# Kernel optimization log

Measured on AMD Instinct MI355X. Metric: run time of the kernel, lower is better.

## Reference

```python
import math
import jax, jax.numpy as jnp
from jax import lax

D_MODEL = 1024
BATCH = 8
SEQ = 2048
DEPTH = 4

GRID_W = 64
CTX_LEN = 256
BLOCK = 128
N_MIXERS = 4
ROPE_BASE = 10000.0
NORM_EPS = 1e-6
LN_EPS = 1e-5
NEG_INF = -1e30
ADA_SCALE = 0.5
WIN_HEADS = 16
WIN_KV_HEADS = 4
WIN_HD = 64
WINDOW = 128
AXG_HEADS = 8
AXG_KV_HEADS = 2
AXG_HD = 128
MLA_HEADS = 16
MLA_Q_LORA = 384
MLA_KV_LORA = 256
MLA_NOPE = 64
MLA_ROPE = 32
MLA_V = 64
DIFF_HEADS = 8
DIFF_HD = 64
N_EXPERTS = 32
TOP_K = 4
EXPERT_FF = 1024
SWIGLU_ALPHA = 1.702
SWIGLU_LIMIT = 7.0
DN_ALPHA = (2 * DEPTH) ** 0.25
DN_BETA = (8 * DEPTH) ** -0.25
N_WIN = (DEPTH + 3) // 4
N_AXG = (DEPTH + 2) // 4
N_MLA = (DEPTH + 1) // 4
N_DIFF = DEPTH // 4


def _layernorm(x, g, b):
    xf = x.astype(jnp.float32)
    mu = jnp.mean(xf, axis=-1, keepdims=True)
    var = jnp.mean(jnp.square(xf - mu), axis=-1, keepdims=True)
    return ((xf - mu) * lax.rsqrt(var + LN_EPS)).astype(x.dtype) * g + b


def _rmsnorm(x, g):
    xf = x.astype(jnp.float32)
    return (xf * lax.rsqrt(jnp.mean(xf * xf, axis=-1, keepdims=True) + NORM_EPS)).astype(x.dtype) * g


def _axial_rope(row, col, dr):
    nf = dr // 4
    inv = ROPE_BASE ** (-jnp.arange(nf, dtype=jnp.float32) / nf)
    ang = jnp.stack([row[:, None] * inv, col[:, None] * inv], axis=1)
    return jnp.cos(ang), jnp.sin(ang)


def _apply_rope(x, tab):
    cos, sin = tab
    nf = x.shape[-1] // 4
    xr = x.reshape(*x.shape[:-1], 2, 2, nf)
    x1, x2 = xr[..., 0, :], xr[..., 1, :]
    shape = (cos.shape[0],) + (1,) * (x.ndim - 3) + cos.shape[1:]
    c = cos.reshape(shape).astype(x.dtype)
    s = sin.reshape(shape).astype(x.dtype)
    return jnp.stack([x1 * c - x2 * s, x1 * s + x2 * c], axis=-2).reshape(x.shape)


def _probs(q, k, scale, mask=None, sink=None):
    s = jnp.einsum('...qhgd,...khd->...hgqk', q, k).astype(jnp.float32) * scale
    if mask is not None:
        s = jnp.where(mask, s, NEG_INF)
    if sink is not None:
        col = jnp.broadcast_to(sink.astype(jnp.float32)[:, :, None, None], s.shape[:-1] + (1,))
        return jax.nn.softmax(jnp.concatenate([s, col], axis=-1), axis=-1)[..., :-1]
    return jax.nn.softmax(s, axis=-1)


def _attend_out(p, v):
    return jnp.einsum('...hgqk,...khd->...qhgd', p.astype(v.dtype), v)


def _sweep(fn, q):
    b_, s_ = q.shape[:2]
    nb = s_ // BLOCK
    qb = jnp.moveaxis(q.reshape(b_, nb, BLOCK, *q.shape[2:]), 1, 0)
    out = lax.map(fn, (jnp.arange(nb), qb))
    return jnp.moveaxis(out, 0, 1).reshape(b_, s_, *out.shape[3:])


def _window_mixer(h, hc, wqkv, bqkv, sink, wo, bo, rope, ctx_out):
    b_, s_, _ = h.shape
    g_ = WIN_HEADS // WIN_KV_HEADS
    nq, nk = WIN_HEADS * WIN_HD, WIN_KV_HEADS * WIN_HD

    def proj(t):
        qkv = t @ wqkv + bqkv
        q = qkv[..., :nq].reshape(*t.shape[:2], WIN_KV_HEADS, g_, WIN_HD)
        k = qkv[..., nq:nq + nk].reshape(*t.shape[:2], WIN_KV_HEADS, WIN_HD)
        v = qkv[..., nq + nk:].reshape(*t.shape[:2], WIN_KV_HEADS, WIN_HD)
        return q, k, v

    q, k, v = proj(h)
    qc, kc, vc = proj(hc)
    q, k = _apply_rope(q, rope), _apply_rope(k, rope)
    scale = WIN_HD ** -0.5
    sink_g = sink.reshape(WIN_KV_HEADS, g_)
    band = BLOCK + 2 * WINDOW
    pad = ((0, 0), (WINDOW, WINDOW), (0, 0), (0, 0))
    kp, vp = jnp.pad(k, pad), jnp.pad(v, pad)
    kj = jnp.arange(band)[None, :]
    in_window = jnp.abs(jnp.arange(BLOCK)[:, None] + WINDOW - kj) <= WINDOW
    ctx_valid = jnp.ones((BLOCK, hc.shape[1]), dtype=bool)

    def block(args):
        idx, qb = args
        start = idx * BLOCK
        kb = lax.dynamic_slice_in_dim(kp, start, band, axis=1)
        vb = lax.dynamic_slice_in_dim(vp, start, band, axis=1)
        kpos = start - WINDOW + kj
        valid = in_window & (kpos >= 0) & (kpos < s_)
        mask = jnp.concatenate([ctx_valid, valid], axis=1)
        p = _probs(qb, jnp.concatenate([kc, kb], axis=1), scale, mask, sink_g)
        return _attend_out(p, jnp.concatenate([vc, vb], axis=1))

    y = _sweep(block, q).reshape(b_, s_, nq) @ wo + bo
    yc = None
    if ctx_out:
        oc = _attend_out(_probs(qc, kc, scale, sink=sink_g), vc)
        yc = oc.reshape(*hc.shape[:2], nq) @ wo + bo
    return y, yc


def _axial_gqa_mixer(h, hc, wqkv, q_norm, k_norm, wo, rope, ctx_out):
    b_, s_, _ = h.shape
    g_ = AXG_HEADS // AXG_KV_HEADS
    nq, nk = AXG_HEADS * AXG_HD, AXG_KV_HEADS * AXG_HD

    def proj(t):
        qkv = t @ wqkv
        q = qkv[..., :nq].reshape(*t.shape[:2], AXG_KV_HEADS, g_, AXG_HD)
        k = qkv[..., nq:nq + nk].reshape(*t.shape[:2], AXG_KV_HEADS, AXG_HD)
        v = qkv[..., nq + nk:].reshape(*t.shape[:2], AXG_KV_HEADS, AXG_HD)
        return _rmsnorm(q, q_norm), _rmsnorm(k, k_norm), v

    q, k, v = proj(h)
    qc, kc, vc = proj(hc)
    q, k = _apply_rope(q, rope), _apply_rope(k, rope)
    scale = AXG_HD ** -0.5
    k_all = jnp.concatenate([kc, k], axis=1)
    v_all = jnp.concatenate([vc, v], axis=1)
    y = _sweep(lambda a: _attend_out(_probs(a[1], k_all, scale), v_all), q).reshape(b_, s_, nq) @ wo
    yc = None
    if ctx_out:
        yc = _attend_out(_probs(qc, kc, scale), vc).reshape(*hc.shape[:2], nq) @ wo
    return y, yc


def _mla_mixer(h, hc, wq_a, q_norm, wq_b, wkv_a, kv_norm, wkv_b, wo, rope, ctx_out):
    b_, s_, _ = h.shape

    def proj(t, rope_tab):
        cq = _rmsnorm(t @ wq_a, q_norm)
        q = (cq @ wq_b).reshape(*t.shape[:2], MLA_HEADS, MLA_NOPE + MLA_ROPE)
        q_nope, q_pe = q[..., :MLA_NOPE], q[..., MLA_NOPE:]
        kv_a = t @ wkv_a
        ckv = _rmsnorm(kv_a[..., :MLA_KV_LORA], kv_norm)
        k_pe = kv_a[..., None, MLA_KV_LORA:]
        kv = (ckv @ wkv_b).reshape(*t.shape[:2], MLA_HEADS, MLA_NOPE + MLA_V)
        k_nope, v = kv[..., :MLA_NOPE], kv[..., MLA_NOPE:]
        if rope_tab is not None:
            q_pe, k_pe = _apply_rope(q_pe, rope_tab), _apply_rope(k_pe, rope_tab)
        q = jnp.concatenate([q_nope, q_pe], axis=-1)[:, :, :, None, :]
        k = jnp.concatenate([k_nope, jnp.broadcast_to(k_pe, k_nope.shape[:-1] + (MLA_ROPE,))], axis=-1)
        return q, k, v

    q, k, v = proj(h, rope)
    qc, kc, vc = proj(hc, None)
    scale = (MLA_NOPE + MLA_ROPE) ** -0.5
    k_all = jnp.concatenate([kc, k], axis=1)
    v_all = jnp.concatenate([vc, v], axis=1)
    nv = MLA_HEADS * MLA_V
    y = _sweep(lambda a: _attend_out(_probs(a[1], k_all, scale), v_all), q).reshape(b_, s_, nv) @ wo
    yc = None
    if ctx_out:
        yc = _attend_out(_probs(qc, kc, scale), vc).reshape(*hc.shape[:2], nv) @ wo
    return y, yc


def _diff_mixer(h, hc, wqkv, lam_p, subln, wo, rope, lambda_init, ctx_out):
    b_, s_, _ = h.shape
    nq = DIFF_HEADS * 2 * DIFF_HD

    def proj(t, rope_tab):
        qkv = t @ wqkv
        q = qkv[..., :nq].reshape(*t.shape[:2], 2 * DIFF_HEADS, DIFF_HD)
        k = qkv[..., nq:2 * nq].reshape(*t.shape[:2], 2 * DIFF_HEADS, DIFF_HD)
        v = qkv[..., 2 * nq:].reshape(*t.shape[:2], DIFF_HEADS, 2 * DIFF_HD)
        if rope_tab is not None:
            q, k = _apply_rope(q, rope_tab), _apply_rope(k, rope_tab)
        return q[..., None, :], k, v

    q, k, v = proj(h, rope)
    qc, kc, vc = proj(hc, None)
    lp = lam_p.astype(jnp.float32)
    lam = jnp.exp(jnp.sum(lp[0] * lp[1])) - jnp.exp(jnp.sum(lp[2] * lp[3])) + lambda_init
    scale = DIFF_HD ** -0.5

    def attend(qb, k_all, v_all):
        p = _probs(qb, k_all, scale)
        p = p.reshape(*p.shape[:-4], DIFF_HEADS, 2, *p.shape[-2:])
        pd = p[..., 0, :, :] - lam * p[..., 1, :, :]
        o = jnp.einsum('...hqk,...khd->...qhd', pd.astype(v_all.dtype), v_all)
        return _rmsnorm(o, subln) * (1.0 - lambda_init)

    k_all = jnp.concatenate([kc, k], axis=1)
    v_all = jnp.concatenate([vc, v], axis=1)
    y = _sweep(lambda a: attend(a[1], k_all, v_all), q).reshape(b_, s_, nq) @ wo
    yc = None
    if ctx_out:
        yc = attend(qc, kc, vc).reshape(*hc.shape[:2], nq) @ wo
    return y, yc


def _clamped_swiglu(u):
    g = jnp.minimum(u[..., ::2], SWIGLU_LIMIT)
    lin = jnp.clip(u[..., 1::2], -SWIGLU_LIMIT, SWIGLU_LIMIT)
    return g * jax.nn.sigmoid(SWIGLU_ALPHA * g) * (lin + 1.0)


def _moe(t, rw, rb, w_in, b_in, w_out, b_out):
    logits = (t @ rw).astype(jnp.float32) + rb.astype(jnp.float32)
    top_v, top_i = lax.top_k(logits, TOP_K)
    gates = jax.nn.softmax(top_v, axis=-1)
    combine = jnp.einsum('tk,tke->te', gates, jax.nn.one_hot(top_i, N_EXPERTS, dtype=jnp.float32)).astype(t.dtype)
    out = jnp.zeros_like(t)
    for e in range(N_EXPERTS):
        u = t @ w_in[e] + b_in[e]
        out = out + combine[:, e:e + 1] * (_clamped_swiglu(u) @ w_out[e] + b_out[e])
    return out


def setup_inputs(seed: int = 0) -> dict:
    key = jax.random.key(seed)
    keys = iter(jax.random.split(key, 64))
    f32 = jnp.float32
    D = D_MODEL

    def nrm(shape, std):
        return jax.random.normal(next(keys), shape, f32) * std

    def gain(shape):
        return 1.0 + nrm(shape, 0.02)

    def vscale(n_qk, n_v):
        return jnp.concatenate([jnp.ones((n_qk,), f32), jnp.full((n_v,), DN_BETA, f32)])

    win_qk = (WIN_HEADS + WIN_KV_HEADS) * WIN_HD
    win_v = WIN_KV_HEADS * WIN_HD
    axg_qk = (AXG_HEADS + AXG_KV_HEADS) * AXG_HD
    axg_v = AXG_KV_HEADS * AXG_HD
# ... rest of the reference not shown
```

## Files before the change

kernel.hip:

```cpp
#include <hip/hip_runtime.h>
#include <cstdio>
#include <cstdint>

#ifndef MK_PER_PHASE
#define MK_PER_PHASE 0
#endif

#ifndef PROBE_DOUBLE
#define PROBE_DOUBLE 0
#endif
#define PREP(bit) for (int rep_ = 0; rep_ < 1 + ((PROBE_DOUBLE >> (bit)) & 1); ++rep_)
#define DI __device__ __forceinline__
#define GAS __attribute__((address_space(1)))
#define LAS __attribute__((address_space(3)))
typedef unsigned short bf16_t;
typedef short bf16x8 __attribute__((ext_vector_type(8)));
typedef float f32x2 __attribute__((ext_vector_type(2)));
typedef float f32x4 __attribute__((ext_vector_type(4)));
typedef float f32x16 __attribute__((ext_vector_type(16)));
typedef unsigned u32x2 __attribute__((ext_vector_type(2)));
typedef unsigned u32x4 __attribute__((ext_vector_type(4)));
typedef __bf16 bfv2 __attribute__((ext_vector_type(2)));

DI unsigned pk2(float lo, float hi) { f32x2 v = {lo, hi}; return __builtin_bit_cast(unsigned, __builtin_convertvector(v, bfv2)); }
DI float bf_lo(unsigned w) { return __uint_as_float(w << 16); }
DI float bf_hi(unsigned w) { return __uint_as_float(w & 0xffff0000u); }
DI float bf2f(bf16_t h) { return __uint_as_float((unsigned)h << 16); }
DI bf16_t f2bf(float f) { return (bf16_t)(pk2(f, 0.f) & 0xffffu); }
DI float shx(float v, int m, int lane) { return __int_as_float(__builtin_amdgcn_ds_bpermute((lane ^ m) << 2, __float_as_int(v))); }
DI float wave_sum(float v, int lane) {
#pragma unroll
    for (int o = 1; o < 64; o <<= 1) v += shx(v, o, lane);
    return v;
}

constexpr int NB = 8, SEQ = 2048, CTXL = 256, DM = 1024, DEPTH = 4;
constexpr int NCTX = NB * CTXL;
constexpr int NT = NCTX + NB * SEQ;
constexpr int NKEY = CTXL + SEQ;
constexpr int NEXP = 32, FF = 1024, CAP = NT;
constexpr int MAXT = 320;
constexpr float DN_ALPHA = 1.681792830507429f;
constexpr float LN_EPS = 1e-5f, NORM_EPS = 1e-6f;
constexpr float LOG2E = 1.4426950408889634f;

constexpr size_t MiB = 1u << 20;
constexpr size_t WS_CTL = 0, CTL_BYTES = 1 * MiB;
constexpr size_t WS_MOD = 1 * MiB;
constexpr size_t WS_ROPE = 2 * MiB;
constexpr size_t WS_WSMALL = 4 * MiB;
constexpr size_t OFF_WQKV0 = 0, OFF_WO0 = 3 * MiB, OFF_WQKV1 = 5 * MiB, OFF_WO1 = 8 * MiB, OFF_WA = 10 * MiB, OFF_WQB = 12 * MiB,
                 OFF_WKVB = 14 * MiB, OFF_WO2 = 15 * MiB, OFF_WQKV3 = 17 * MiB, OFF_WO3 = 23 * MiB;
constexpr size_t WS_WIN = 32 * MiB;
constexpr size_t WS_WOUT = WS_WIN + 512 * MiB;
constexpr size_t WS_X = WS_WOUT + 256 * MiB;
constexpr size_t WS_H = WS_X + 72 * MiB;
constexpr size_t WS_RAW = WS_H + 36 * MiB;
constexpr size_t WS_CQ = WS_RAW + 108 * MiB;
constexpr size_t WS_CKV = WS_CQ + 14 * MiB;
constexpr size_t WS_KPE = WS_CKV + 9 * MiB;
constexpr size_t WS_Q2 = WS_KPE + 2 * MiB;
constexpr size_t WS_KV2 = WS_Q2 + 54 * MiB;
constexpr size_t WS_KF = WS_KV2 + 72 * MiB;
constexpr size_t WS_VT = WS_KF + 54 * MiB;
constexpr size_t WS_O = WS_VT + 36 * MiB;
constexpr size_t WS_Y = WS_O + 36 * MiB;
constexpr size_t WS_LIST = WS_Y + 72 * MiB;
constexpr size_t WS_GATE = WS_LIST + 3 * MiB;
constexpr size_t WS_POS = WS_GATE + 1 * MiB;
constexpr size_t WS_GS = WS_POS + 1 * MiB;
constexpr size_t WS_HS = WS_GS + 1 * MiB;
constexpr size_t WS_ACT = WS_HS + 160 * MiB;
constexpr size_t WS_YS = WS_ACT + 160 * MiB;
constexpr size_t WS_HLO = WS_YS + 160 * MiB;
constexpr size_t WS_RWT = WS_HLO + 36 * MiB;
constexpr size_t WS_END = WS_RWT + 1 * MiB;
constexpr int CW_CNT = 64;
constexpr int CW_BAR = 4096;

constexpr int RT16 = 0, RT32 = RT16 + 2 * 2048 * 2 * 16, RT8 = RT32 + 2 * 2048 * 2 * 32, RT_END = RT8 + 2 * 2048 * 2 * 8;

constexpr int RING_BYTES = 131072;
constexpr int MISC_OFF = RING_BYTES;
constexpr int LDS_BYTES = 147456;
constexpr int MW_TP = 64, MW_CP = 128, MW_TEXP = 192, MW_PTR = 512, MW_CN = 600, MW_IDX = 1024;

namespace pg8 {
constexpr int BM = 256, BK = 64, HALF = 128, HTB = HALF * BK * 2, STAGE_BYTES = 8 * HTB;
__host__ __device__ __forceinline__ int lds_byte(int r, int c) { const int st = (r >> 4) * 2 + (c >> 5), rr = r & 15, cc = c & 31, ob = rr * 64 + cc * 2; return st * 1024 + (ob ^ (((ob >> 9) & 1) << 5)); }
__host__ __device__ __forceinline__ void stage_rc(int b, int& R, int& C) { const int st = b / 1024, sb = b % 1024, swz = sb ^ (((sb >> 9) & 1) << 5); R = (st >> 1) * 16 + swz / 64; C = (st & 1) * 32 + (swz % 64) / 2; }
__host__ __device__ __forceinline__ int perm32(int rho) { const int n = rho >> 4, i = rho & 15; return 8 * (i >> 2) + 4 * n + (i & 3); }

struct Unit { unsigned ao, bo; int r0, c0, aux; unsigned io; int nvalid; };
typedef __amdgpu_buffer_rsrc_t rsrc_t;
DI rsrc_t make_rsrc(const void* base) { return __builtin_amdgcn_make_buffer_rsrc((void*)base, 0, 0x7fffffff, 0x00020000); }

template <bool GATHER, class Epi, class Sched>
// ... 256 lines not shown
            const unsigned tg = og / nx;
            if (og + 1u == (tg + 1u) * nx) xb_add(&bar[XB_TOPGEN], 1u);
            else XB_SPIN(xb_ld(&bar[XB_TOPGEN]) == tg, bar);
            __builtin_amdgcn_fence(__ATOMIC_ACQUIRE, "agent");
            xb_add(&bar[XB_XGEN(b.x)], 1u);
            asm volatile("s_waitcnt vmcnt(0)" ::: "memory");
        } else {
            XB_SPIN(xb_ld(&bar[XB_XGEN(b.x)]) == gen, bar);
            __builtin_amdgcn_fence(__ATOMIC_ACQUIRE, "agent");
            asm volatile("s_waitcnt vmcnt(0)" ::: "memory");
        }
    }
    __syncthreads();
}

struct Args { const float* in[36]; float* out; unsigned char* ws; int ph_lo, ph_hi; };
enum { I_X = 0, I_C, I_CTX, I_CCTX, I_ADAW, I_ADAB, I_LN1G, I_LN1B, I_LN2G, I_LN2B, I_WIN_WQKV, I_WIN_BQKV, I_WIN_SINK, I_WIN_WO, I_WIN_BO,
       I_AXG_WQKV, I_AXG_QN, I_AXG_KN, I_AXG_WO, I_MLA_WQA, I_MLA_QN, I_MLA_WQB, I_MLA_WKVA, I_MLA_KVN, I_MLA_WKVB, I_MLA_WO,
       I_DIFF_WQKV, I_DIFF_LAM, I_DIFF_SUBLN, I_DIFF_WO, I_RW, I_RB, I_WIN, I_BIN, I_WOUT, I_BOUT };

struct Ctx {
    LAS unsigned char* lds; volatile LAS unsigned* misc; unsigned char* ws; int tid, lane, wave, vcu, G;
};
extern __shared__ __attribute__((aligned(16))) unsigned char lds_raw[];
DI Ctx make_ctx(unsigned char* ws, int wave_s) {
    int bx = blockIdx.x, G = gridDim.x;
    asm volatile("" : "+s"(bx), "+s"(G), "+s"(wave_s)); asm volatile("" : "+s"(ws));
    unsigned z = 0u; asm volatile("" : "+v"(z));
    const int tid = wave_s * 64 + (int)__builtin_amdgcn_mbcnt_hi(~0u, __builtin_amdgcn_mbcnt_lo(~0u, z));
    Ctx C; C.lds = (LAS unsigned char*)lds_raw; C.misc = (volatile LAS unsigned*)(C.lds + MISC_OFF); C.ws = ws;
    C.tid = tid; C.lane = tid & 63; C.wave = wave_s;
    C.G = G; C.vcu = (G % 8 == 0) ? (bx % 8) * (G / 8) + bx / 8 : bx;
    return C;
}
DI const float* inp(const Ctx& C, int i) {
    const unsigned lo = __builtin_amdgcn_readfirstlane(C.misc[MW_PTR + 2 * i]), hi = __builtin_amdgcn_readfirstlane(C.misc[MW_PTR + 2 * i + 1]);
    return (const float*)(((unsigned long long)hi << 32) | lo);
}
DI int modidx(int row) { return row < NCTX ? 8 : ((row - NCTX) >> 11); }
DI const float* modp(const Ctx& C, int l, int m, int part) { return (const float*)(C.ws + WS_MOD) + ((size_t)(l * 9 + m) * 6 + part) * DM; }

DI void sincos_acc(float ang, float& s, float& c) {
    const double x = (double)ang; const int q = (int)__builtin_rint(x * 0.6366197723675814); const double rd = x - (double)q * 1.5707963267948966;
    const float r = (float)rd, r2 = r * r;
    const float sp = r + r * r2 * (-1.6666654611e-1f + r2 * (8.3321608736e-3f + r2 * (-1.9515295891e-4f)));
    const float cp = 1.0f - 0.5f * r2 + r2 * r2 * (4.166664568298827e-2f + r2 * (-1.388731625493765e-3f + r2 * 2.443315711809948e-5f));
    switch (q & 3) { case 0: s = sp; c = cp; break; case 1: s = cp; c = -sp; break; case 2: s = -sp; c = -cp; break; default: s = -cp; c = sp; break; }
}
DI void cvt_item(const float* src, int N, bf16_t* dst, int Kd, int row_off, int k0, int n0, int lane) {
    const int n = n0 + lane; const bool valid = n < N;
    const float* sp = src + (size_t)k0 * N + (valid ? n : 0);
    float v[64];
#pragma unroll
    for (int i = 0; i < 64; ++i) v[i] = sp[(size_t)i * N];
    if (valid) {
        bf16_t* dp = dst + (size_t)(row_off + n) * Kd + k0;
#pragma unroll
        for (int j = 0; j < 8; ++j) { u32x4 w; w.x = pk2(v[8 * j], v[8 * j + 1]); w.y = pk2(v[8 * j + 2], v[8 * j + 3]); w.z = pk2(v[8 * j + 4], v[8 * j + 5]); w.w = pk2(v[8 * j + 6], v[8 * j + 7]);
            *(u32x4*)(dp + 8 * j) = w; }
    }
}
DI bool cvt_mat(int& r, const float* src, int K, int N, bf16_t* dst, int row_off, int lane) {
    const int nb = (N + 63) >> 6, items = (K >> 6) * nb;
    if (r < items) { const int kb = r / nb, nbk = r - kb * nb; cvt_item(src, N, dst, K, row_off, kb * 64, nbk * 64, lane); return true; }
    r -= items; return false;
}
DI void phase_prologue(int wave_s, unsigned char* ws0) {
    const Ctx C = make_ctx(ws0, wave_s); unsigned char* ws = C.ws;
    if (C.vcu < 384) {
        LAS float* sv = (LAS float*)C.lds; LAS float* part = sv + 9 * 1024;
        for (int i = C.tid; i < 9 * 1024; i += 512) { const int m = i >> 10, k = i & 1023; const float c = m < 8 ? inp(C, I_C)[m * 1024 + k] : inp(C, I_CCTX)[k]; sv[i] = c / (1.0f + expf(-c)); }
        __syncthreads();
        for (int it = C.vcu; it < 384; it += C.G) {
            const int l = it / 96, cg = it - l * 96;
            const float* w = inp(C, I_ADAW) + (size_t)l * 1024 * 6144 + cg * 64 + C.lane;
            float acc[9];
#pragma unroll
            for (int m = 0; m < 9; ++m) acc[m] = 0.f;
#pragma unroll 32
            for (int kk = 0; kk < 128; ++kk) { const int k = C.wave * 128 + kk; const float wv = w[(size_t)k * 6144];
#pragma unroll
                for (int m = 0; m < 9; ++m) acc[m] += sv[m * 1024 + k] * wv; }
#pragma unroll
            for (int m = 0; m < 9; ++m) part[(C.wave * 9 + m) * 64 + C.lane] = acc[m];
            __syncthreads();
            for (int i = C.tid; i < 576; i += 512) { const int m = i >> 6, j = i & 63; float s = 0.f;
#pragma unroll
                for (int w8 = 0; w8 < 8; ++w8) s += part[(w8 * 9 + m) * 64 + j];
                const int col = cg * 64 + j; ((float*)(ws + WS_MOD))[(size_t)(l * 9 + m) * 6144 + col] = s + inp(C, I_ADAB)[l * 6144 + col]; }
            __syncthreads();
        }
    }
    {
        float* rt = (float*)(ws + WS_ROPE);
        const int total = 2048 * 2 * (16 + 32 + 8);
        for (int i = C.vcu * 512 + C.tid; i < total; i += C.G * 512) {
            int nf, base, idx = i;
            if (idx < 2048 * 2 * 16) { nf = 16; base = RT16; } else if ((idx -= 2048 * 2 * 16) < 2048 * 2 * 32) { nf = 32; base = RT32; } else { idx -= 2048 * 2 * 32; nf = 8; base = RT8; }
            const int f = idx % nf, half = (idx / nf) & 1, pos = idx / (2 * nf);
            const float pv = (float)(half == 0 ? (pos >> 6) : (pos & 63));
            const float inv = exp2f(-((float)f / (float)nf) * 13.287712379549449f);
            const float ang = pv * inv; float s, c; sincos_acc(ang, s, c);
            rt[base + idx] = c; rt[base + 2048 * 2 * nf + idx] = s;
        }
    }
    {
        bf16_t* wsm = (bf16_t*)(ws + WS_WSMALL);
// ... 182 lines not shown

template <int DQK, int DV, bool DIFF, bool WIN>
DI void attn_unit(const Ctx& C, const AttnP& P, int b, int hsel, int qt, bool ctxq) {
    constexpr int KH = DIFF ? 2 : 1, KS = DQK * 2 + 16, VS = 136, KBYTES = KH * 64 * KS, BUFB = KBYTES + DV * VS;
    constexpr int KCH = DQK / 8, NKC = KH * 64 * KCH, NKL = (NKC + 511) / 512, NVC = DV * 8, NVL = NVC / 512;
    constexpr int QROWS = DIFF ? 128 : 256, NKS = DQK / 16, NDV = DV / 32;
    static_assert(2 * BUFB <= RING_BYTES, "attention LDS");
    const int tid = C.tid, lane = C.lane, wave = C.wave, r = lane & 31, h = lane >> 5;
    const int wg = DIFF ? (wave >> 2) : 0, wrow = (DIFF ? (wave & 3) : wave) * 32;
    const int hq = DIFF ? 2 * hsel + wg : hsel, hk0 = DIFF ? 2 * hsel : hsel / P.G, hv = DIFF ? hsel : hsel / P.G;
    const int qrow0 = ctxq ? b * CTXL : NCTX + b * SEQ + qt * QROWS;
    int t_lo = 0, t_hi = 0;
    if (!ctxq) { if (WIN) { t_lo = 4 * qt - 2; if (t_lo < 0) t_lo = 0; t_hi = 4 * qt + 6; if (t_hi > 32) t_hi = 32; } else { t_lo = 0; t_hi = 32; } }
    const int ntile = 4 + (t_hi - t_lo);
    LAS unsigned char* lds = C.lds;
    bf16x8 qf[NKS];
    { const bf16_t* qptr = P.Q + (size_t)(qrow0 + wrow + r) * P.qp + hq * DQK + 8 * h;
#pragma unroll
      for (int ks = 0; ks < NKS; ++ks) qf[ks] = *(const bf16x8*)(qptr + ks * 16); }
    u32x4 kreg[NKL], vreg[NVL];
    const bf16_t* vbase = P.Vt + (size_t)(b * P.HV + hv) * DV * NKEY;
#define ATT_LOAD(j) do { const int _j = (j); const int krow0 = _j < 4 ? b * CTXL + _j * 64 : NCTX + b * SEQ + (t_lo + _j - 4) * 64; const int vkey0 = _j < 4 ? _j * 64 : CTXL + (t_lo + _j - 4) * 64; \
        _Pragma("unroll") for (int i = 0; i < NKL; ++i) { const int c = tid + i * 512; if (NKC % 512 == 0 || c < NKC) { const int kh = c / (64 * KCH), rem = c - kh * (64 * KCH), key = rem / KCH, dc = rem - key * KCH; \
            kreg[i] = *(const u32x4*)(P.K + (size_t)(krow0 + key) * P.kp + (hk0 + kh) * DQK + dc * 8); } } \
        _Pragma("unroll") for (int i = 0; i < NVL; ++i) { const int c = tid + i * 512; const int dv = c >> 3, kc = c & 7; vreg[i] = *(const u32x4*)(vbase + (size_t)dv * NKEY + vkey0 + kc * 8); } } while (0)
#define ATT_WRITE(buf) do { LAS unsigned char* _b = lds + (buf) * BUFB; \
        _Pragma("unroll") for (int i = 0; i < NKL; ++i) { const int c = tid + i * 512; if (NKC % 512 == 0 || c < NKC) { const int kh = c / (64 * KCH), rem = c - kh * (64 * KCH), key = rem / KCH, dc = rem - key * KCH; \
            *(LAS u32x4*)(_b + kh * 64 * KS + key * KS + dc * 16) = kreg[i]; } } \
        _Pragma("unroll") for (int i = 0; i < NVL; ++i) { const int c = tid + i * 512; const int dv = c >> 3, kc = c & 7; LAS unsigned char* d = _b + KBYTES + dv * VS + kc * 16; \
            *(LAS u32x2*)d = (u32x2){vreg[i].x, vreg[i].y}; *(LAS u32x2*)(d + 8) = (u32x2){vreg[i].z, vreg[i].w}; } } while (0)
    f32x16 o[NDV];
#pragma unroll
    for (int d = 0; d < NDV; ++d)
#pragma unroll
        for (int i = 0; i < 16; ++i) o[d][i] = 0.f;
    float m_run = -INFINITY, l_run = 0.f;
    const int qpos = qt * QROWS + wrow + r;
    __syncthreads();
    ATT_LOAD(0); ATT_WRITE(0);
    __syncthreads();
    for (int j = 0; j < ntile; ++j) {
        const int cur = j & 1;
        const LAS unsigned char* kb_ = lds + cur * BUFB + wg * 64 * KS + r * KS + 16 * h;
        const LAS unsigned char* vb_ = lds + cur * BUFB + KBYTES + r * VS + 8 * h;
        f32x16 s0, s1;
#pragma unroll
        for (int i = 0; i < 16; ++i) { s0[i] = 0.f; s1[i] = 0.f; }
#pragma unroll
        for (int ks = 0; ks < NKS; ++ks) {
            const bf16x8 a0 = *(const LAS bf16x8*)(kb_ + ks * 32), a1 = *(const LAS bf16x8*)(kb_ + 32 * KS + ks * 32);
            s0 = __builtin_amdgcn_mfma_f32_32x32x16_bf16(a0, qf[ks], s0, 0, 0, 0);
            s1 = __builtin_amdgcn_mfma_f32_32x32x16_bf16(a1, qf[ks], s1, 0, 0, 0);
        }
        float mx = -INFINITY;
#pragma unroll
        for (int i = 0; i < 16; ++i) { s0[i] *= P.cscale; s1[i] *= P.cscale; }
        if (WIN) { if (!ctxq && j >= 4) { const int kp0 = (t_lo + j - 4) * 64;
#pragma unroll
            for (int i = 0; i < 16; ++i) { const int k0 = kp0 + crow(i, h), d0 = qpos - k0, d1 = d0 - 32;
                if (d0 > 128 || d0 < -128) s0[i] = -INFINITY; if (d1 > 128 || d1 < -128) s1[i] = -INFINITY; } } }
#pragma unroll
        for (int i = 0; i < 16; ++i) mx = fmaxf(mx, fmaxf(s0[i], s1[i]));
        mx = fmaxf(mx, shx(mx, 32, lane));
        const float m_new = fmaxf(m_run, mx);
        const float alpha = __builtin_amdgcn_exp2f(m_run - m_new);
        float rs = 0.f;
#pragma unroll
        for (int i = 0; i < 16; ++i) { s0[i] = __builtin_amdgcn_exp2f(s0[i] - m_new); s1[i] = __builtin_amdgcn_exp2f(s1[i] - m_new); rs += s0[i] + s1[i]; }
        rs += shx(rs, 32, lane);
        l_run = l_run * alpha + rs; m_run = m_new;
        if (!__all(alpha == 1.0f)) {
#pragma unroll
            for (int d = 0; d < NDV; ++d)
#pragma unroll
                for (int i = 0; i < 16; ++i) o[d][i] *= alpha;
        }
        if (j + 1 < ntile) ATT_LOAD(j + 1);
        bf16x8 pf[2][2];
#pragma unroll
        for (int s = 0; s < 2; ++s) {
            u32x4 w0, w1;
            w0.x = pk2(s0[8 * s + 0], s0[8 * s + 1]); w0.y = pk2(s0[8 * s + 2], s0[8 * s + 3]); w0.z = pk2(s0[8 * s + 4], s0[8 * s + 5]); w0.w = pk2(s0[8 * s + 6], s0[8 * s + 7]);
            w1.x = pk2(s1[8 * s + 0], s1[8 * s + 1]); w1.y = pk2(s1[8 * s + 2], s1[8 * s + 3]); w1.z = pk2(s1[8 * s + 4], s1[8 * s + 5]); w1.w = pk2(s1[8 * s + 6], s1[8 * s + 7]);
            pf[0][s] = __builtin_bit_cast(bf16x8, w0); pf[1][s] = __builtin_bit_cast(bf16x8, w1);
        }
#pragma unroll
        for (int d = 0; d < NDV; ++d)
#pragma unroll
            for (int kb = 0; kb < 2; ++kb)
#pragma unroll
                for (int s = 0; s < 2; ++s) {
                    const LAS unsigned char* vp = vb_ + d * 32 * VS + kb * 64 + s * 32;
                    const u32x2 lo = *(const LAS u32x2*)vp, hi = *(const LAS u32x2*)(vp + 16);
                    const u32x4 vv = {lo.x, lo.y, hi.x, hi.y};
                    o[d] = __builtin_amdgcn_mfma_f32_32x32x16_bf16(__builtin_bit_cast(bf16x8, vv), pf[kb][s], o[d], 0, 0, 0);
                }
        if (j + 1 < ntile) ATT_WRITE(cur ^ 1);
        __syncthreads();
    }
#undef ATT_LOAD
#undef ATT_WRITE
    float lfin = l_run, fsc = 1.0f;
    if (WIN) { const float sk = P.sink[hq] * LOG2E; const float m2 = fmaxf(m_run, sk); fsc = __builtin_amdgcn_exp2f(m_run - m2); lfin = l_run * fsc + __builtin_amdgcn_exp2f(sk - m2); }
    const float inv = fsc / lfin;
    bf16_t* orow = P.O + (size_t)(qrow0 + wrow + r) * DM;
    if (!DIFF) {
#pragma unroll
        for (int d = 0; d < NDV; ++d)
#pragma unroll
            for (int g = 0; g < 4; ++g) { u32x2 w; w.x = pk2(o[d][4 * g] * inv, o[d][4 * g + 1] * inv); w.y = pk2(o[d][4 * g + 2] * inv, o[d][4 * g + 3] * inv);
                *(u32x2*)(orow + hq * DV + d * 32 + 8 * g + 4 * h) = w; }
    } else {
        LAS float* o2 = (LAS float*)lds;
        if (wg == 1) {
#pragma unroll
            for (int d = 0; d < NDV; ++d)
#pragma unroll
                for (int g = 0; g < 4; ++g) *(LAS f32x4*)(o2 + (wrow + r) * 132 + d * 32 + 8 * g + 4 * h) = (f32x4){o[d][4 * g] * inv, o[d][4 * g + 1] * inv, o[d][4 * g + 2] * inv, o[d][4 * g + 3] * inv};
        }
        __syncthreads();
        if (wg == 0) {
            float ssq = 0.f;
#pragma unroll
            for (int d = 0; d < NDV; ++d)
#pragma unroll
                for (int g = 0; g < 4; ++g) { const f32x4 t = *(const LAS f32x4*)(o2 + (wrow + r) * 132 + d * 32 + 8 * g + 4 * h);
#pragma unroll
                    for (int i = 0; i < 4; ++i) { const float v = o[d][4 * g + i] * inv - P.lam * t[i]; o[d][4 * g + i] = v; ssq += v * v; } }
            ssq += shx(ssq, 32, lane);
// ... 32 lines not shown
    for (int u = C.vcu; u < 1024 + 128; u += C.G) {
        if (u < 1024) { const int b = u >> 7, rem = u & 127; attn_unit<96, 64, false, false>(C, P, b, rem >> 3, rem & 7, false); }
        else { const int v = u - 1024; attn_unit<96, 64, false, false>(C, P, v >> 4, v & 15, 0, true); }
    }
}
DI void ph_attn3(int wave_s, unsigned char* ws0) {
    const Ctx C = make_ctx(ws0, wave_s); unsigned char* ws = C.ws; const float* lp = inp(C, I_DIFF_LAM); const float* subln = inp(C, I_DIFF_SUBLN); AttnP P = attn_base(ws); const bf16_t* RAW = (const bf16_t*)(ws + WS_RAW);
    P.Q = RAW; P.qp = 3072; P.K = RAW + 1024; P.kp = 3072; P.G = 1; P.HV = 8; P.cscale = 0.125f * LOG2E; P.subln = subln;
    const float linit = 0.8f - 0.6f * expf(-0.3f * 3.0f);
    const float s1 = wave_sum(lp[C.lane] * lp[64 + C.lane], C.lane), s2 = wave_sum(lp[128 + C.lane] * lp[192 + C.lane], C.lane);
    P.lam = expf(s1) - expf(s2) + linit; P.osc = 1.0f - linit;
    for (int u = C.vcu; u < 1024; u += C.G) { const int b = u >> 7, rem = u & 127; attn_unit<64, 128, true, false>(C, P, b, rem >> 4, rem & 15, false); }
}

DI void moe_tables(const Ctx& C, int l) {
    const unsigned* cnt = (const unsigned*)(C.ws + WS_CTL) + CW_CNT + l * 32;
    __syncthreads();
    if (C.tid == 0) {
        unsigned t = 0, c = 0;
#pragma nounroll
        for (int e = 0; e < NEXP; ++e) { const unsigned n = __hip_atomic_load(cnt + e, __ATOMIC_RELAXED, __HIP_MEMORY_SCOPE_AGENT); C.misc[MW_TP + e] = t; C.misc[MW_CP + e] = c; C.misc[MW_CN + e] = n; const unsigned nt = (n + 255u) >> 8;
            for (unsigned i = 0; i < nt; ++i) C.misc[MW_TEXP + t + i] = (unsigned)e; t += nt; c += n; }
        C.misc[MW_TP + 32] = t; C.misc[MW_CP + 32] = c;
    }
    __syncthreads();
    __builtin_amdgcn_sched_barrier(0);
}

DI void ln1_rows2(const Ctx& C, int l, int row0, int row1, bool two) {
    unsigned char* ws = C.ws; float* X = (float*)(ws + WS_X); const float* Y = (const float*)(ws + WS_Y); bf16_t* H = (bf16_t*)(ws + WS_H); bf16_t* HLO = (bf16_t*)(ws + WS_HLO);
    f32x4 xa[4], ya[4], xb[4], yb[4];
    ld_row(X + (size_t)row0 * DM, C.lane, xa); ld_row(Y + (size_t)row0 * DM, C.lane, ya);
    if (two) { ld_row(X + (size_t)row1 * DM, C.lane, xb); ld_row(Y + (size_t)row1 * DM, C.lane, yb); }
#pragma unroll
    for (int rr = 0; rr < 2; ++rr) {
        if (rr == 1 && !two) break;
        const int row = rr ? row1 : row0; const int m = modidx(row);
        f32x4 x[4], g1[4], h[4]; ld_row(modp(C, l, m, 2), C.lane, g1);
#pragma unroll
        for (int j = 0; j < 4; ++j) x[j] = (rr ? xb[j] : xa[j]) * DN_ALPHA + g1[j] * (rr ? yb[j] : ya[j]);
        layernorm_row(x, inp(C, I_LN1G) + l * DM, inp(C, I_LN1B) + l * DM, C.lane);
        st_row(X + (size_t)row * DM, C.lane, x);
        modulate_row(x, modp(C, l, m, 3), modp(C, l, m, 4), C.lane, h);
#pragma unroll
        for (int j = 0; j < 4; ++j) {
            u32x2 whi; whi.x = pk2(h[j][0], h[j][1]); whi.y = pk2(h[j][2], h[j][3]);
            u32x2 wlo; wlo.x = pk2(h[j][0] - bf_lo(whi.x), h[j][1] - bf_hi(whi.x)); wlo.y = pk2(h[j][2] - bf_lo(whi.y), h[j][3] - bf_hi(whi.y));
            *(u32x2*)(H + (size_t)row * DM + j * 256 + C.lane * 4) = whi; *(u32x2*)(HLO + (size_t)row * DM + j * 256 + C.lane * 4) = wlo;
        }
    }
}
DI void phase_ln1(int wave_s, unsigned char* ws0, int l) {
    const Ctx C = make_ctx(ws0, wave_s); unsigned char* ws = C.ws;
    LAS float* logits = (LAS float*)C.lds;
    LAS int* lsel = (LAS int*)(logits + 8 * 16 * 33);
    LAS int* lslot = lsel + 288;
    const int rbase = l == 3 ? NCTX : 0, nrows = NT - rbase;
    const int rpb = (nrows + C.G - 1) / C.G;
    const int brow0 = rbase + C.vcu * rpb; int bn = NT - brow0; if (bn > rpb) bn = rpb; if (bn < 0) bn = 0; if (bn > 72) bn = 72;
    for (int i = C.wave; i < bn; i += 16) ln1_rows2(C, l, brow0 + i, brow0 + i + 8, i + 8 < bn);
    asm volatile("s_waitcnt vmcnt(0)" ::: "memory");
    __syncthreads();
    const bf16_t* H = (const bf16_t*)(ws + WS_H); const bf16_t* HLO = (const bf16_t*)(ws + WS_HLO);
    const bf16_t* RWH = (const bf16_t*)(ws + WS_RWT) + (size_t)l * 2 * 32 * 1024; const bf16_t* RWL = RWH + 32 * 1024;
    const float* rb = inp(C, I_RB) + l * NEXP; float* gate = (float*)(ws + WS_GATE);
    const int ntile = (bn + 15) >> 4;
    if (C.wave < ntile) {
        const int fr = C.lane & 15, fq = C.lane >> 4;
        int ar = C.wave * 16 + fr; if (ar >= bn) ar = bn - 1;
        const bf16_t* ah_p = H + (size_t)(brow0 + ar) * DM + fq * 8; const bf16_t* al_p = HLO + (size_t)(brow0 + ar) * DM + fq * 8;
        const bf16_t* bh_p = RWH + (size_t)fr * DM + fq * 8; const bf16_t* bl_p = RWL + (size_t)fr * DM + fq * 8;
        f32x4 acc0 = {0.f, 0.f, 0.f, 0.f}, acc1 = {0.f, 0.f, 0.f, 0.f};
#pragma unroll 4
        for (int ks = 0; ks < 32; ++ks) {
            const bf16x8 ah = *(const bf16x8*)(ah_p + ks * 32), al = *(const bf16x8*)(al_p + ks * 32);
            const bf16x8 bh0 = *(const bf16x8*)(bh_p + ks * 32), bl0 = *(const bf16x8*)(bl_p + ks * 32);
            const bf16x8 bh1 = *(const bf16x8*)(bh_p + 16 * DM + ks * 32), bl1 = *(const bf16x8*)(bl_p + 16 * DM + ks * 32);
            acc0 = __builtin_amdgcn_mfma_f32_16x16x32_bf16(ah, bh0, acc0, 0, 0, 0); acc0 = __builtin_amdgcn_mfma_f32_16x16x32_bf16(al, bh0, acc0, 0, 0, 0); acc0 = __builtin_amdgcn_mfma_f32_16x16x32_bf16(ah, bl0, acc0, 0, 0, 0);
            acc1 = __builtin_amdgcn_mfma_f32_16x16x32_bf16(ah, bh1, acc1, 0, 0, 0); acc1 = __builtin_amdgcn_mfma_f32_16x16x32_bf16(al, bh1, acc1, 0, 0, 0); acc1 = __builtin_amdgcn_mfma_f32_16x16x32_bf16(ah, bl1, acc1, 0, 0, 0);
        }
        LAS float* lg = logits + C.wave * 16 * 33;
        const float rb0 = rb[fr], rb1 = rb[16 + fr];
#pragma unroll
        for (int i = 0; i < 4; ++i) { lg[(4 * fq + i) * 33 + fr] = acc0[i] + rb0; lg[(4 * fq + i) * 33 + 16 + fr] = acc1[i] + rb1; }
        asm volatile("s_waitcnt lgkmcnt(0)" ::: "memory");
        if (C.lane < 16 && C.wave * 16 + C.lane < bn) {
            const int r = C.lane, li = (C.wave * 16 + r) * 4, grow = brow0 + C.wave * 16 + r;
            float v0 = -INFINITY, v1 = -INFINITY, v2 = -INFINITY, v3 = -INFINITY; int i0 = 0, i1 = 0, i2 = 0, i3 = 0;
            for (int e = 0; e < 32; ++e) { const float x = lg[r * 33 + e];
                if (x > v3) { if (x > v2) { v3 = v2; i3 = i2; if (x > v1) { v2 = v1; i2 = i1; if (x > v0) { v1 = v0; i1 = i0; v0 = x; i0 = e; } else { v1 = x; i1 = e; } } else { v2 = x; i2 = e; } } else { v3 = x; i3 = e; } } }
            const float e1 = expf(v1 - v0), e2 = expf(v2 - v0), e3 = expf(v3 - v0), inv = 1.0f / (1.0f + e1 + e2 + e3);
            lsel[li] = i0; lsel[li + 1] = i1; lsel[li + 2] = i2; lsel[li + 3] = i3;
            lslot[li] = grow * 4; lslot[li + 1] = grow * 4 + 1; lslot[li + 2] = grow * 4 + 2; lslot[li + 3] = grow * 4 + 3;
            *(f32x4*)(gate + (size_t)grow * 4) = (f32x4){inv, e1 * inv, e2 * inv, e3 * inv};
        }
    }
    __syncthreads();
    if (C.tid < 32) {
        const int e = C.tid, nsel = bn * 4; int n = 0;
        for (int i = 0; i < nsel; ++i) n += (lsel[i] == e) ? 1 : 0;
        if (n) {
            unsigned* cnt = (unsigned*)(ws + WS_CTL) + CW_CNT + l * 32 + e;
            const unsigned base = __hip_atomic_fetch_add(cnt, (unsigned)n, __ATOMIC_RELAXED, __HIP_MEMORY_SCOPE_AGENT);
            int* list = (int*)(ws + WS_LIST) + (size_t)e * CAP + base; int j = 0;
            for (int i = 0; i < nsel; ++i) if (lsel[i] == e) { list[j] = lslot[i]; ++j; }
        }
    }
    __syncthreads();
}

DI void phase_ln2(int wave_s, unsigned char* ws0, int l) {
    const Ctx C = make_ctx(ws0, wave_s); unsigned char* ws = C.ws; float* X = (float*)(ws + WS_X); bf16_t* H = (bf16_t*)(ws + WS_H); const bf16_t* YS = (const bf16_t*)(ws + WS_YS);
    const int r0 = l == 3 ? NCTX : 0;
    for (int rowa = r0 + C.vcu * 8 + C.wave; rowa < NT; rowa += 2 * C.G * 8) {
        const int rowb = rowa + C.G * 8; const bool two = rowb < NT;
        f32x4 xs[2][4], ys[2][4];
#pragma unroll
        for (int rr = 0; rr < 2; ++rr) { if (rr == 1 && !two) break; const int row = rr ? rowb : rowa;
            ld_row(X + (size_t)row * DM, C.lane, xs[rr]);
            u32x2 w[4][4];
#pragma unroll
            for (int k = 0; k < 4; ++k)
#pragma unroll
                for (int j = 0; j < 4; ++j) w[k][j] = *(const u32x2*)(YS + ((size_t)row * 4 + k) * DM + j * 256 + C.lane * 4);
#pragma unroll
            for (int j = 0; j < 4; ++j) { ys[rr][j] = (f32x4){0.f, 0.f, 0.f, 0.f};
#pragma unroll
                for (int k = 0; k < 4; ++k) ys[rr][j] += (f32x4){bf_lo(w[k][j].x), bf_hi(w[k][j].x), bf_lo(w[k][j].y), bf_hi(w[k][j].y)}; } }
#pragma unroll
        for (int rr = 0; rr < 2; ++rr) { if (rr == 1 && !two) break; const int row = rr ? rowb : rowa; const int m = modidx(row);
            f32x4 x[4], g2[4]; ld_row(modp(C, l, m, 5), C.lane, g2);
#pragma unroll
            for (int j = 0; j < 4; ++j) x[j] = xs[rr][j] * DN_ALPHA + g2[j] * ys[rr][j];
            layernorm_row(x, inp(C, I_LN2G) + l * DM, inp(C, I_LN2B) + l * DM, C.lane);
            if (l == 3) { st_row((float*)inp(C, 36) + (size_t)(row - NCTX) * DM, C.lane, x); }
            else { st_row(X + (size_t)row * DM, C.lane, x); f32x4 h[4]; modulate_row(x, modp(C, l + 1, m, 0), modp(C, l + 1, m, 1), C.lane, h); st_row_bf(H + (size_t)row * DM, C.lane, h); } }
    }
}

DI void ph_gemm_bf16(int wave_s, unsigned char* ws0, const bf16_t* A, const bf16_t* Bt, int M, int N, int K, bf16_t* out, int ldc, int bias_idx) {
    const Ctx C = make_ctx(ws0, wave_s); const float* bias = bias_idx >= 0 ? inp(C, bias_idx) : nullptr;
    pg8::DenseOrder S; S.nN = N / 256; S.nunits = (M / 256) * S.nN; S.G = C.G; S.c = C.vcu; S.r0 = 0; S.step = 256u * (unsigned)K * 2u;
    pg8::EpiBf16 E{out, ldc, bias};
    pg8::gemm_phase<false, pg8::EpiBf16, pg8::DenseOrder>(C.lds, nullptr, nullptr, C.tid, K, pg8::make_rsrc(A), pg8::make_rsrc(Bt), S, E);
}
DI void ph_gemm_wo(int wave_s, unsigned char* ws0, const bf16_t* W, int r0, int bias_idx) {
    const Ctx C = make_ctx(ws0, wave_s); unsigned char* ws = C.ws; const float* bias = bias_idx >= 0 ? inp(C, bias_idx) : nullptr;
    pg8::DenseOrder S; S.nN = 4; S.nunits = ((NT - r0) / 256) * 4; S.G = C.G; S.c = C.vcu; S.r0 = r0; S.step = 256u * 1024u * 2u;
    pg8::EpiF32 E{(float*)(ws + WS_Y), DM, bias};
    pg8::gemm_phase<false, pg8::EpiF32, pg8::DenseOrder>(C.lds, nullptr, nullptr, C.tid, 1024, pg8::make_rsrc((const bf16_t*)(ws + WS_O) + (size_t)r0 * DM), pg8::make_rsrc(W), S, E);
}
DI void ph_moe1(int wave_s, unsigned char* ws0, int l) {
    const Ctx C = make_ctx(ws0, wave_s); unsigned char* ws = C.ws; const float* b_in = inp(C, I_BIN);
    moe_tables(C, l);
    pg8::MoeOrder<3, 2048> S; S.misc = C.misc; S.G = C.G; S.c = C.vcu;
    pg8::EpiSwiglu E{(bf16_t*)(ws + WS_ACT), b_in + (size_t)l * 32 * 2048};
    pg8::gemm_phase<true, pg8::EpiSwiglu, pg8::MoeOrder<3, 2048>>(C.lds, (LAS int*)(C.lds + MISC_OFF) + MW_IDX, (const int*)(ws + WS_LIST), C.tid, 1024,
        pg8::make_rsrc(ws + WS_H), pg8::make_rsrc(ws + WS_WIN + (size_t)l * 32 * 2048 * 1024 * 2), S, E);
}
DI void ph_moe2(int wave_s, unsigned char* ws0, int l) {
// ... 99 lines not shown
```

Before: 5.111 ms.

## Split-K router GEMM across waves, LDS-atomic expert binning, lazy softmax rescale, nontemporal weight loads

The MoE router in phase_ln1 now splits the K dimension across all 8 waves, with each wave covering up to 5 row tiles. Partial logits are reduced in LDS, so the GEMM no longer runs on just the few waves that own row tiles. Expert list binning changes from 32 threads scanning every selection serially to LDS atomics that assign a rank per selection, followed by a parallel scatter. Separately, the attention online softmax only rescales the running max when the new max exceeds it by a threshold of 8 in log2 units, and folds the scale into an fma. Weight conversion loads become nontemporal. The lazy rescale lets exponentials reach up to 2^8 before rescaling, which adds some risk to precision and range.

```diff
diff --git a/kernel.hip b/kernel.hip
--- a/kernel.hip
+++ b/kernel.hip
@@ -43,6 +43,7 @@
 constexpr float DN_ALPHA = 1.681792830507429f;
 constexpr float LN_EPS = 1e-5f, NORM_EPS = 1e-6f;
 constexpr float LOG2E = 1.4426950408889634f;
+constexpr float ATT_THR = 8.0f;
 
 constexpr size_t MiB = 1u << 20;
 constexpr size_t WS_CTL = 0, CTL_BYTES = 1 * MiB;
@@ -405,7 +406,7 @@
     const float* sp = src + (size_t)k0 * N + (valid ? n : 0);
     float v[64];
 #pragma unroll
-    for (int i = 0; i < 64; ++i) v[i] = sp[(size_t)i * N];
+    for (int i = 0; i < 64; ++i) v[i] = __builtin_nontemporal_load(sp + (size_t)i * N);
     if (valid) {
         bf16_t* dp = dst + (size_t)(row_off + n) * Kd + k0;
 #pragma unroll
@@ -694,29 +695,28 @@
             s0 = __builtin_amdgcn_mfma_f32_32x32x16_bf16(a0, qf[ks], s0, 0, 0, 0);
             s1 = __builtin_amdgcn_mfma_f32_32x32x16_bf16(a1, qf[ks], s1, 0, 0, 0);
         }
-        float mx = -INFINITY;
-#pragma unroll
-        for (int i = 0; i < 16; ++i) { s0[i] *= P.cscale; s1[i] *= P.cscale; }
         if (WIN) { if (!ctxq && j >= 4) { const int kp0 = (t_lo + j - 4) * 64;
 #pragma unroll
             for (int i = 0; i < 16; ++i) { const int k0 = kp0 + crow(i, h), d0 = qpos - k0, d1 = d0 - 32;
                 if (d0 > 128 || d0 < -128) s0[i] = -INFINITY; if (d1 > 128 || d1 < -128) s1[i] = -INFINITY; } } }
+        float mx = -INFINITY;
 #pragma unroll
         for (int i = 0; i < 16; ++i) mx = fmaxf(mx, fmaxf(s0[i], s1[i]));
-        mx = fmaxf(mx, shx(mx, 32, lane));
-        const float m_new = fmaxf(m_run, mx);
-        const float alpha = __builtin_amdgcn_exp2f(m_run - m_new);
+        mx = fmaxf(mx, shx(mx, 32, lane)) * P.cscale;
+        if (!__all(mx <= m_run + ATT_THR)) {
+            const float m_new = fmaxf(m_run, mx);
+            const float alpha = __builtin_amdgcn_exp2f(m_run - m_new);
+            l_run *= alpha; m_run = m_new;
+#pragma unroll
+            for (int d = 0; d < NDV; ++d)
+#pragma unroll
+                for (int i = 0; i < 16; ++i) o[d][i] *= alpha;
+        }
         float rs = 0.f;
 #pragma unroll
-        for (int i = 0; i < 16; ++i) { s0[i] = __builtin_amdgcn_exp2f(s0[i] - m_new); s1[i] = __builtin_amdgcn_exp2f(s1[i] - m_new); rs += s0[i] + s1[i]; }
+        for (int i = 0; i < 16; ++i) { s0[i] = __builtin_amdgcn_exp2f(fmaf(s0[i], P.cscale, -m_run)); s1[i] = __builtin_amdgcn_exp2f(fmaf(s1[i], P.cscale, -m_run)); rs += s0[i] + s1[i]; }
         rs += shx(rs, 32, lane);
-        l_run = l_run * alpha + rs; m_run = m_new;
-        if (!__all(alpha == 1.0f)) {
-#pragma unroll
-            for (int d = 0; d < NDV; ++d)
-#pragma unroll
-                for (int i = 0; i < 16; ++i) o[d][i] *= alpha;
-        }
+        l_run += rs;
         if (j + 1 < ntile) ATT_LOAD(j + 1);
         bf16x8 pf[2][2];
 #pragma unroll
@@ -855,60 +855,73 @@
 }
 DI void phase_ln1(int wave_s, unsigned char* ws0, int l) {
     const Ctx C = make_ctx(ws0, wave_s); unsigned char* ws = C.ws;
-    LAS float* logits = (LAS float*)C.lds;
-    LAS int* lsel = (LAS int*)(logits + 8 * 16 * 33);
+    LAS float* part = (LAS float*)C.lds;
+    LAS float* logits = part + 8 * 80 * 33;
+    LAS int* lsel = (LAS int*)(logits + 80 * 33);
     LAS int* lslot = lsel + 288;
+    LAS int* lrank = lslot + 288;
+    LAS int* lcnt = lrank + 288;
+    LAS int* lbase = lcnt + 32;
     const int rbase = l == 3 ? NCTX : 0, nrows = NT - rbase;
     const int rpb = (nrows + C.G - 1) / C.G;
     const int brow0 = rbase + C.vcu * rpb; int bn = NT - brow0; if (bn > rpb) bn = rpb; if (bn < 0) bn = 0; if (bn > 72) bn = 72;
     for (int i = C.wave; i < bn; i += 16) ln1_rows2(C, l, brow0 + i, brow0 + i + 8, i + 8 < bn);
+    if (C.tid < 32) lcnt[C.tid] = 0;
     asm volatile("s_waitcnt vmcnt(0)" ::: "memory");
     __syncthreads();
     const bf16_t* H = (const bf16_t*)(ws + WS_H); const bf16_t* HLO = (const bf16_t*)(ws + WS_HLO);
     const bf16_t* RWH = (const bf16_t*)(ws + WS_RWT) + (size_t)l * 2 * 32 * 1024; const bf16_t* RWL = RWH + 32 * 1024;
     const float* rb = inp(C, I_RB) + l * NEXP; float* gate = (float*)(ws + WS_GATE);
     const int ntile = (bn + 15) >> 4;
-    if (C.wave < ntile) {
-        const int fr = C.lane & 15, fq = C.lane >> 4;
-        int ar = C.wave * 16 + fr; if (ar >= bn) ar = bn - 1;
-        const bf16_t* ah_p = H + (size_t)(brow0 + ar) * DM + fq * 8; const bf16_t* al_p = HLO + (size_t)(brow0 + ar) * DM + fq * 8;
-        const bf16_t* bh_p = RWH + (size_t)fr * DM + fq * 8; const bf16_t* bl_p = RWL + (size_t)fr * DM + fq * 8;
-        f32x4 acc0 = {0.f, 0.f, 0.f, 0.f}, acc1 = {0.f, 0.f, 0.f, 0.f};
-#pragma unroll 4
-        for (int ks = 0; ks < 32; ++ks) {
-            const bf16x8 ah = *(const bf16x8*)(ah_p + ks * 32), al = *(const bf16x8*)(al_p + ks * 32);
-            const bf16x8 bh0 = *(const bf16x8*)(bh_p + ks * 32), bl0 = *(const bf16x8*)(bl_p + ks * 32);
-            const bf16x8 bh1 = *(const bf16x8*)(bh_p + 16 * DM + ks * 32), bl1 = *(const bf16x8*)(bl_p + 16 * DM + ks * 32);
-            acc0 = __builtin_amdgcn_mfma_f32_16x16x32_bf16(ah, bh0, acc0, 0, 0, 0); acc0 = __builtin_amdgcn_mfma_f32_16x16x32_bf16(al, bh0, acc0, 0, 0, 0); acc0 = __builtin_amdgcn_mfma_f32_16x16x32_bf16(ah, bl0, acc0, 0, 0, 0);
-            acc1 = __builtin_amdgcn_mfma_f32_16x16x32_bf16(ah, bh1, acc1, 0, 0, 0); acc1 = __builtin_amdgcn_mfma_f32_16x16x32_bf16(al, bh1, acc1, 0, 0, 0); acc1 = __builtin_amdgcn_mfma_f32_16x16x32_bf16(ah, bl1, acc1, 0, 0, 0);
-        }
-        LAS float* lg = logits + C.wave * 16 * 33;
-        const float rb0 = rb[fr], rb1 = rb[16 + fr];
-#pragma unroll
-        for (int i = 0; i < 4; ++i) { lg[(4 * fq + i) * 33 + fr] = acc0[i] + rb0; lg[(4 * fq + i) * 33 + 16 + fr] = acc1[i] + rb1; }
-        asm volatile("s_waitcnt lgkmcnt(0)" ::: "memory");
-        if (C.lane < 16 && C.wave * 16 + C.lane < bn) {
-            const int r = C.lane, li = (C.wave * 16 + r) * 4, grow = brow0 + C.wave * 16 + r;
-            float v0 = -INFINITY, v1 = -INFINITY, v2 = -INFINITY, v3 = -INFINITY; int i0 = 0, i1 = 0, i2 = 0, i3 = 0;
-            for (int e = 0; e < 32; ++e) { const float x = lg[r * 33 + e];
-                if (x > v3) { if (x > v2) { v3 = v2; i3 = i2; if (x > v1) { v2 = v1; i2 = i1; if (x > v0) { v1 = v0; i1 = i0; v0 = x; i0 = e; } else { v1 = x; i1 = e; } } else { v2 = x; i2 = e; } } else { v3 = x; i3 = e; } } }
-            const float e1 = expf(v1 - v0), e2 = expf(v2 - v0), e3 = expf(v3 - v0), inv = 1.0f / (1.0f + e1 + e2 + e3);
-            lsel[li] = i0; lsel[li + 1] = i1; lsel[li + 2] = i2; lsel[li + 3] = i3;
-            lslot[li] = grow * 4; lslot[li + 1] = grow * 4 + 1; lslot[li + 2] = grow * 4 + 2; lslot[li + 3] = grow * 4 + 3;
-            *(f32x4*)(gate + (size_t)grow * 4) = (f32x4){inv, e1 * inv, e2 * inv, e3 * inv};
-        }
-    }
-    __syncthreads();
-    if (C.tid < 32) {
-        const int e = C.tid, nsel = bn * 4; int n = 0;
-        for (int i = 0; i < nsel; ++i) n += (lsel[i] == e) ? 1 : 0;
-        if (n) {
-            unsigned* cnt = (unsigned*)(ws + WS_CTL) + CW_CNT + l * 32 + e;
-            const unsigned base = __hip_atomic_fetch_add(cnt, (unsigned)n, __ATOMIC_RELAXED, __HIP_MEMORY_SCOPE_AGENT);
-            int* list = (int*)(ws + WS_LIST) + (size_t)e * CAP + base; int j = 0;
-            for (int i = 0; i < nsel; ++i) if (lsel[i] == e) { list[j] = lslot[i]; ++j; }
-        }
-    }
+    if (bn > 0) {
+        const int fr = C.lane & 15, fq = C.lane >> 4, kw = C.wave * 128 + fq * 8;
+        f32x4 acc[5][2];
+#pragma unroll
+        for (int t = 0; t < 5; ++t) { acc[t][0] = (f32x4){0.f, 0.f, 0.f, 0.f}; acc[t][1] = (f32x4){0.f, 0.f, 0.f, 0.f}; }
+#pragma unroll
+        for (int ks = 0; ks < 4; ++ks) {
+            const int k0 = kw + ks * 32;
+            const bf16x8 bh0 = *(const bf16x8*)(RWH + (size_t)fr * DM + k0), bl0 = *(const bf16x8*)(RWL + (size_t)fr * DM + k0);
+            const bf16x8 bh1 = *(const bf16x8*)(RWH + (size_t)(16 + fr) * DM + k0), bl1 = *(const bf16x8*)(RWL + (size_t)(16 + fr) * DM + k0);
+#pragma unroll
+            for (int t = 0; t < 5; ++t) if (t < ntile) {
+                int ar = t * 16 + fr; if (ar >= bn) ar = bn - 1;
+                const bf16x8 ah = *(const bf16x8*)(H + (size_t)(brow0 + ar) * DM + k0), al = *(const bf16x8*)(HLO + (size_t)(brow0 + ar) * DM + k0);
+                acc[t][0] = __builtin_amdgcn_mfma_f32_16x16x32_bf16(ah, bh0, acc[t][0], 0, 0, 0); acc[t][0] = __builtin_amdgcn_mfma_f32_16x16x32_bf16(al, bh0, acc[t][0], 0, 0, 0); acc[t][0] = __builtin_amdgcn_mfma_f32_16x16x32_bf16(ah, bl0, acc[t][0], 0, 0, 0);
+                acc[t][1] = __builtin_amdgcn_mfma_f32_16x16x32_bf16(ah, bh1, acc[t][1], 0, 0, 0); acc[t][1] = __builtin_amdgcn_mfma_f32_16x16x32_bf16(al, bh1, acc[t][1], 0, 0, 0); acc[t][1] = __builtin_amdgcn_mfma_f32_16x16x32_bf16(ah, bl1, acc[t][1], 0, 0, 0);
+            }
+        }
+        LAS float* pw = part + C.wave * 80 * 33;
+#pragma unroll
+        for (int t = 0; t < 5; ++t) if (t < ntile) {
+#pragma unroll
+            for (int i = 0; i < 4; ++i) { pw[(t * 16 + 4 * fq + i) * 33 + fr] = acc[t][0][i]; pw[(t * 16 + 4 * fq + i) * 33 + 16 + fr] = acc[t][1][i]; } }
+    }
+    __syncthreads();
+    for (int idx = C.tid; idx < bn * 32; idx += 512) { const int r = idx >> 5, e = idx & 31; float sm = 0.f;
+#pragma unroll
+        for (int w = 0; w < 8; ++w) sm += part[(w * 80 + r) * 33 + e];
+        logits[r * 33 + e] = sm + rb[e]; }
+    __syncthreads();
+    if (C.tid < bn) {
+        const int r = C.tid, li = r * 4, grow = brow0 + r;
+        float v0 = -INFINITY, v1 = -INFINITY, v2 = -INFINITY, v3 = -INFINITY; int i0 = 0, i1 = 0, i2 = 0, i3 = 0;
+        for (int e = 0; e < 32; ++e) { const float x = logits[r * 33 + e];
+            if (x > v3) { if (x > v2) { v3 = v2; i3 = i2; if (x > v1) { v2 = v1; i2 = i1; if (x > v0) { v1 = v0; i1 = i0; v0 = x; i0 = e; } else { v1 = x; i1 = e; } } else { v2 = x; i2 = e; } } else { v3 = x; i3 = e; } } }
+        const float e1 = expf(v1 - v0), e2 = expf(v2 - v0), e3 = expf(v3 - v0), inv = 1.0f / (1.0f + e1 + e2 + e3);
+        lsel[li] = i0; lsel[li + 1] = i1; lsel[li + 2] = i2; lsel[li + 3] = i3;
+        lslot[li] = grow * 4; lslot[li + 1] = grow * 4 + 1; lslot[li + 2] = grow * 4 + 2; lslot[li + 3] = grow * 4 + 3;
+        *(f32x4*)(gate + (size_t)grow * 4) = (f32x4){inv, e1 * inv, e2 * inv, e3 * inv};
+    }
+    __syncthreads();
+    const int nsel = bn * 4;
+    if (C.tid < nsel) lrank[C.tid] = __hip_atomic_fetch_add(lcnt + lsel[C.tid], 1, __ATOMIC_RELAXED, __HIP_MEMORY_SCOPE_WORKGROUP);
+    __syncthreads();
+    if (C.tid < 32) { const int n = lcnt[C.tid]; int base = 0;
+        if (n) base = (int)__hip_atomic_fetch_add((unsigned*)(ws + WS_CTL) + CW_CNT + l * 32 + C.tid, (unsigned)n, __ATOMIC_RELAXED, __HIP_MEMORY_SCOPE_AGENT);
+        lbase[C.tid] = base; }
+    __syncthreads();
+    if (C.tid < nsel) { const int e = lsel[C.tid]; ((int*)(ws + WS_LIST))[(size_t)e * CAP + lbase[e] + lrank[C.tid]] = lslot[C.tid]; }
     __syncthreads();
 }
 
```

After: 4.966 ms. 2.8% less time.
